# Optimization experiments

Hardware: AMD Instinct MI355X
Metric: run time of the kernel (lower is better)

Reference implementation:

```python
"""Hybrid bidirectional encoder trunk (2 layers) applied to two request groups with shared weights.

Layer 0 (even): macaron half-SwiGLU -> [Conformer conv module | Hyena-2 bidirectional long conv] as parallel
                channel groups (one combined input projection, one output projection) -> macaron half-SwiGLU.
Layer 1 (odd):  macaron half-SwiGLU -> windowed GQA (+-128 tokens, ALiBi, per-head sink logit) -> macaron half-SwiGLU.
Every sub-layer: RMSNorm pre-norm, adaLN shift/scale/gate from a per-sequence conditioning vector. Final RMSNorm.

Inputs:  x_prompt (BATCH, SEQ, D_MODEL), x_sample (DEC_BATCH, DEC_SEQ, D_MODEL),
         c_prompt (BATCH, D_MODEL), c_sample (DEC_BATCH, D_MODEL), weights.
Outputs: (y_prompt (BATCH, SEQ, D_MODEL), y_sample (DEC_BATCH, DEC_SEQ, D_MODEL)).
"""
import math
import jax, jax.numpy as jnp
from jax import lax
import numpy as np

D_MODEL = 1024
BATCH = 2
SEQ = 16384
DEPTH = 2
DEC_BATCH = 1
DEC_SEQ = 16384

N_EVEN = (DEPTH + 1) // 2
N_ODD = DEPTH // 2
N_SUB = 3
D_FF = 2816
EPS = 1e-6
D_A = D_MODEL // 2
CONV_W = 31
D_B = D_MODEL // 2
HY_ORDER = 2
HY_SHORT = 3
HY_EMB = 33
HY_BANDS = (HY_EMB - 1) // 2
HY_HIDDEN = 64
HY_FAST_PCT = 0.3
HY_SLOW_PCT = 1.5
HY_TARGET = 1e-2
D_AB_IN = 2 * D_A + (HY_ORDER + 1) * D_B
N_HEADS = 16
N_KV = 4
GROUP = N_HEADS // N_KV
HEAD_DIM = 64
WINDOW = 128
BLOCK = 128
NEG = -1e30


def rms_norm(x, g):
    xf = x.astype(jnp.float32)
    y = xf * lax.rsqrt(jnp.mean(xf * xf, axis=-1, keepdims=True) + EPS)
    return (y * g.astype(jnp.float32)).astype(x.dtype)


def layer_norm(x, g, b):
    xf = x.astype(jnp.float32)
    mu = jnp.mean(xf, axis=-1, keepdims=True)
    var = jnp.mean(jnp.square(xf - mu), axis=-1, keepdims=True)
    y = (xf - mu) * lax.rsqrt(var + EPS)
    return (y * g.astype(jnp.float32) + b.astype(jnp.float32)).astype(x.dtype)


def modulate(h, shift, scale):
    return h * (1 + scale[:, None, :]) + shift[:, None, :]


def swiglu(h, w_in, w_out):
    g, u = jnp.split(h @ w_in, 2, axis=-1)
    return (jax.nn.silu(g) * u) @ w_out


def depthwise_conv(x, w, b):
    pad = w.shape[0] // 2
    y = lax.conv_general_dilated(
        x, w[:, None, :].astype(x.dtype), window_strides=(1,), padding=[(pad, pad)],
        dimension_numbers=("NWC", "WIO", "NWC"), feature_group_count=x.shape[-1])
    return y + b.astype(x.dtype)


def hyena_filters_freq(L, w1, b1, w2, b2, w3, freq):
    """Implicit two-sided filters for positions 0..L-1, returned as rfft over length 2L: (L+1, ORDER, D_B)."""
    f32 = jnp.float32
    t = jnp.linspace(0.0, 1.0, L, dtype=f32)
    w = 2.0 * math.pi * jnp.arange(L, dtype=f32) / L
    bands = jnp.linspace(1e-4, HY_BANDS - 1, HY_BANDS, dtype=f32)
    fw = w[:, None] * bands[None, :]
    feats = jnp.concatenate([t[:, None], jnp.cos(fw), -jnp.sin(fw)], axis=-1)
    fr = freq.astype(f32)
    h = jnp.sin(fr * (feats @ w1.astype(f32) + b1.astype(f32)))
    h = jnp.sin(fr * (h @ w2.astype(f32) + b2.astype(f32)))
    h = (h @ w3.astype(f32)).reshape(L, 2, HY_ORDER, D_B)
    max_decay = math.log(HY_TARGET) / HY_FAST_PCT
    min_decay = math.log(HY_TARGET) / HY_SLOW_PCT
    deltas = jnp.abs(jnp.linspace(min_decay, max_decay, D_B, dtype=f32))
    h = h * jnp.exp(-t[:, None] * deltas[None, :])[:, None, None, :]
    fwd, bwd = h[:, 0], h[:, 1]
    k = jnp.concatenate([fwd, jnp.zeros((1, HY_ORDER, D_B), f32), bwd[1:][::-1]], axis=0)
    k = k * lax.rsqrt(jnp.sum(k * k, axis=0, keepdims=True) + EPS)
    return jnp.fft.rfft(k, axis=0)


def fft_long_conv(z, k_f, skip):
    L = z.shape[1]
    zf = z.astype(jnp.float32)
    y = jnp.fft.irfft(jnp.fft.rfft(zf, n=2 * L, axis=1) * k_f[None], n=2 * L, axis=1)[:, :L]
    return (y + zf * skip.astype(jnp.float32)).astype(z.dtype)


def conv_hyena_mixer(h, w_in, conv_w, conv_b, ln_g, ln_b, short_w, short_b,
                     hw1, hb1, hw2, hb2, hw3, hfreq, hskip, w_out):
    L = h.shape[1]
    proj = h @ w_in
    a, bp = proj[..., :2 * D_A], proj[..., 2 * D_A:]
    a = jax.nn.glu(a, axis=-1)
    a = jax.nn.silu(layer_norm(depthwise_conv(a, conv_w, conv_b), ln_g, ln_b))
    bp = depthwise_conv(bp, short_w, short_b)
    v, x1, x2 = jnp.split(bp, 3, axis=-1)
    k_f = hyena_filters_freq(L, hw1, hb1, hw2, hb2, hw3, hfreq)
    z = x1 * fft_long_conv(v, k_f[:, 0], hskip[0])
    z = x2 * fft_long_conv(z, k_f[:, 1], hskip[1])
    return jnp.concatenate([a, z], axis=-1) @ w_out


def alibi_slopes():
    return np.asarray([2.0 ** (-8.0 * (i + 1) / N_HEADS) for i in range(N_HEADS)], np.float32)


def window_attention(h, w_qkv, sink, w_out):
    B, L, _ = h.shape
    nb = L // BLOCK
    qkv = h @ w_qkv
    nq, nk = N_HEADS * HEAD_DIM, N_KV * HEAD_DIM
    q = qkv[..., :nq].reshape(B, nb, BLOCK, N_KV, GROUP, HEAD_DIM)
    k = qkv[..., nq:nq + nk].reshape(B, L, N_KV, HEAD_DIM)
    v = qkv[..., nq + nk:].reshape(B, L, N_KV, HEAD_DIM)

    def band(t):
        tp = jnp.pad(t, ((0, 0), (BLOCK, BLOCK), (0, 0), (0, 0))).reshape(B, nb + 2, BLOCK, N_KV, HEAD_DIM)
        return jnp.concatenate([tp[:, :-2], tp[:, 1:-1], tp[:, 2:]], axis=2)

    kb, vb = band(k), band(v)
    s = jnp.einsum("bnqkgd,bnskd->bnkgqs", q, kb).astype(jnp.float32) * (HEAD_DIM ** -0.5)
    qi = np.arange(BLOCK)[:, None]
    kj = np.arange(3 * BLOCK)[None, :]
    dist = kj - BLOCK - qi
    kpos = (np.arange(nb)[:, None, None] - 1) * BLOCK + kj[None]
    valid = (np.abs(dist)[None] <= WINDOW) & (kpos >= 0) & (kpos < L)
    slopes = jnp.asarray(alibi_slopes()).reshape(N_KV, GROUP)
    bias = -slopes[:, :, None, None] * jnp.asarray(np.abs(dist), jnp.float32)[None, None]
    s = jnp.where(jnp.asarray(valid)[None, :, None, None], s + bias[None, None], NEG)
    snk = sink.astype(jnp.float32).reshape(N_KV, GROUP)[None, None, :, :, None]
    m = jnp.maximum(jnp.max(s, axis=-1), snk)
    p = jnp.exp(s - m[..., None])
    denom = jnp.sum(p, axis=-1) + jnp.exp(snk - m)
    o = jnp.einsum("bnkgqs,bnskd->bnqkgd", p, vb.astype(jnp.float32))
    o = o / jnp.moveaxis(denom, 4, 2)[..., None]
    return o.reshape(B, L, N_HEADS * HEAD_DIM).astype(h.dtype) @ w_out


def trunk(x, c, ada_w, ada_b, norm_g, ffn_w_in, ffn_w_out, final_g,
          ab_w_in, conv_w, conv_b, conv_ln_g, conv_ln_b, hy_short_w, hy_short_b,
          hy_w1, hy_b1, hy_w2, hy_b2, hy_w3, hy_freq, hy_skip, ab_w_out,
          attn_w_qkv, attn_sink, attn_w_out):
    cs = jax.nn.silu(c)
    for i in range(DEPTH):
        mod = cs @ ada_w[i] + ada_b[i]
        sh1, sc1, g1, sh2, sc2, g2, sh3, sc3, g3 = jnp.split(mod, 3 * N_SUB, axis=-1)
        h = modulate(rms_norm(x, norm_g[i, 0]), sh1, sc1)
        x = x + 0.5 * g1[:, None, :] * swiglu(h, ffn_w_in[i, 0], ffn_w_out[i, 0])
        h = modulate(rms_norm(x, norm_g[i, 1]), sh2, sc2)
        j = i // 2
        if i % 2 == 0:
            y = conv_hyena_mixer(h, ab_w_in[j], conv_w[j], conv_b[j], conv_ln_g[j], conv_ln_b[j],
                                 hy_short_w[j], hy_short_b[j], hy_w1[j], hy_b1[j], hy_w2[j], hy_b2[j],
                                 hy_w3[j], hy_freq[j], hy_skip[j], ab_w_out[j])
        else:
            y = window_attention(h, attn_w_qkv[j], attn_sink[j], attn_w_out[j])
        x = x + g2[:, None, :] * y
        h = modulate(rms_norm(x, norm_g[i, 2]), sh3, sc3)
        x = x + 0.5 * g3[:, None, :] * swiglu(h, ffn_w_in[i, 1], ffn_w_out[i, 1])
    return rms_norm(x, final_g)


def setup_inputs(seed: int = 0) -> dict:
    key = jax.random.key(seed)
    ks = iter(jax.random.split(key, 40))
    f32 = jnp.float32

    def nrm(shape, scale):
        return jax.random.normal(next(ks), shape, f32) * scale

    D = D_MODEL
    return {
        "x_prompt": nrm((BATCH, SEQ, D), 1.0),
        "x_sample": nrm((DEC_BATCH, DEC_SEQ, D), 1.0),
        "c_prompt": nrm((BATCH, D), 1.0),
        "c_sample": nrm((DEC_BATCH, D), 1.0),
        "ada_w": nrm((DEPTH, D, 3 * N_SUB * D), 0.02),
        "ada_b": nrm((DEPTH, 3 * N_SUB * D), 0.02),
        "norm_g": 1.0 + nrm((DEPTH, N_SUB, D), 0.05),
        "ffn_w_in": nrm((DEPTH, 2, D, 2 * D_FF), D ** -0.5),
        "ffn_w_out": nrm((DEPTH, 2, D_FF, D), D_FF ** -0.5),
        "final_g": 1.0 + nrm((D,), 0.05),
        "ab_w_in": nrm((N_EVEN, D, D_AB_IN), D ** -0.5),
        "conv_w": nrm((N_EVEN, CONV_W, D_A), CONV_W ** -0.5),
        "conv_b": nrm((N_EVEN, D_A), 0.02),
        "conv_ln_g": 1.0 + nrm((N_EVEN, D_A), 0.05),
        "conv_ln_b": nrm((N_EVEN, D_A), 0.02),
        "hy_short_w": nrm((N_EVEN, HY_SHORT, (HY_ORDER + 1) * D_B), HY_SHORT ** -0.5),
        "hy_short_b": nrm((N_EVEN, (HY_ORDER + 1) * D_B), 0.02),
        "hy_w1": nrm((N_EVEN, HY_EMB, HY_HIDDEN), HY_EMB ** -0.5),
        "hy_b1": nrm((N_EVEN, HY_HIDDEN), 0.1),
        "hy_w2": nrm((N_EVEN, HY_HIDDEN, HY_HIDDEN), HY_HIDDEN ** -0.5),
        "hy_b2": nrm((N_EVEN, HY_HIDDEN), 0.1),
        "hy_w3": nrm((N_EVEN, HY_HIDDEN, 2 * HY_ORDER * D_B), HY_HIDDEN ** -0.5),
        "hy_freq": 1.0 + nrm((N_EVEN, HY_HIDDEN), 0.1),
        "hy_skip": nrm((N_EVEN, HY_ORDER, D_B), 0.1),
        "ab_w_out": nrm((N_EVEN, D_A + D_B, D), (D_A + D_B) ** -0.5),
        "attn_w_qkv": nrm((N_ODD, D, (N_HEADS + 2 * N_KV) * HEAD_DIM), D ** -0.5),
        "attn_sink": nrm((N_ODD, N_HEADS), 0.5),
        "attn_w_out": nrm((N_ODD, N_HEADS * HEAD_DIM, D), (N_HEADS * HEAD_DIM) ** -0.5),
    }


def reference(x_prompt, x_sample, c_prompt, c_sample, ada_w, ada_b, norm_g, ffn_w_in, ffn_w_out,
              final_g, ab_w_in, conv_w, conv_b, conv_ln_g, conv_ln_b, hy_short_w, hy_short_b,
              hy_w1, hy_b1, hy_w2, hy_b2, hy_w3, hy_freq, hy_skip, ab_w_out,
              attn_w_qkv, attn_sink, attn_w_out):
    y_prompt = trunk(x_prompt, c_prompt, ada_w, ada_b, norm_g, ffn_w_in, ffn_w_out, final_g,
                     ab_w_in, conv_w, conv_b, conv_ln_g, conv_ln_b, hy_short_w, hy_short_b,
                     hy_w1, hy_b1, hy_w2, hy_b2, hy_w3, hy_freq, hy_skip, ab_w_out,
                     attn_w_qkv, attn_sink, attn_w_out)
    y_sample = trunk(x_sample, c_sample, ada_w, ada_b, norm_g, ffn_w_in, ffn_w_out, final_g,
                     ab_w_in, conv_w, conv_b, conv_ln_g, conv_ln_b, hy_short_w, hy_short_b,
                     hy_w1, hy_b1, hy_w2, hy_b2, hy_w3, hy_freq, hy_skip, ab_w_out,
                     attn_w_qkv, attn_sink, attn_w_out)
    return (y_prompt, y_sample)
```

## Files before the change

kernel.hip:

```cpp
#include <hip/hip_runtime.h>
#include <hip/hip_cooperative_groups.h>
#include <cstdio>
namespace cg = cooperative_groups;

#ifndef PM
#define PM 0xffff
#endif
#define EN(b) ((PM >> (b)) & 1)
#ifndef RM
#define RM 0
#endif
#define REP(b) for (int rep_ = 0; rep_ < 1 + ((RM >> (b)) & 1); ++rep_)
#ifndef N_LAUNCH_MODE
#define N_LAUNCH_MODE 1
#endif

#define LAS __attribute__((address_space(3)))
typedef unsigned short bf16_t;
typedef short bf16x8 __attribute__((ext_vector_type(8)));
typedef float f32x4 __attribute__((ext_vector_type(4)));
typedef float f32x16 __attribute__((ext_vector_type(16)));
typedef unsigned u32x4 __attribute__((ext_vector_type(4)));
typedef unsigned u32x2 __attribute__((ext_vector_type(2)));
typedef __bf16 bf16x2v __attribute__((ext_vector_type(2)));
// ... 203 lines not shown
#undef PG8_WAIT_L
#undef PG8_BAR
#undef PG8_SCHED
}
}

struct EpiSwiglu {
    static constexpr bool PERM = true;
    bf16_t* O;
    __device__ __forceinline__ void operator()(const f32x4 (&acc)[2][2][4][2], const pg8::Unit& u, int wr, int wc, int fr, int fq) const {
        const int row0 = u.pm * 256 + wr * 64 + fr, col0 = u.pn * 128 + wc * 32 + 8 * fq;
#pragma unroll
        for (int ai = 0; ai < 2; ++ai)
#pragma unroll
            for (int m = 0; m < 4; ++m) {
                bf16_t* rowp = O + (size_t)(row0 + ai * 128 + m * 16) * DFF + col0;
                float v[8];
#pragma unroll
                for (int n = 0; n < 2; ++n)
#pragma unroll
                    for (int j = 0; j < 4; ++j) { const float gg = acc[ai][0][m][n][j], uu = acc[ai][1][m][n][j]; v[n * 4 + j] = gg * fsigmoid(gg) * uu; }
                u32x4 w; w.x = pk_bf16(v[0], v[1]); w.y = pk_bf16(v[2], v[3]); w.z = pk_bf16(v[4], v[5]); w.w = pk_bf16(v[6], v[7]);
                *(u32x4*)rowp = w;
            }
    }
};
struct EpiBf16 {
    static constexpr bool PERM = true;
    bf16_t* O; int ldc;
    __device__ __forceinline__ void operator()(const f32x4 (&acc)[2][2][4][2], const pg8::Unit& u, int wr, int wc, int fr, int fq) const {
        const int row0 = u.pm * 256 + wr * 64 + fr, col0 = u.pn * 256 + wc * 32 + 8 * fq;
#pragma unroll
        for (int ai = 0; ai < 2; ++ai)
#pragma unroll
            for (int m = 0; m < 4; ++m) {
                bf16_t* rowp = O + (size_t)(row0 + ai * 128 + m * 16) * ldc + col0;
#pragma unroll
                for (int bj = 0; bj < 2; ++bj) {
                    const f32x4 v0 = acc[ai][bj][m][0], v1 = acc[ai][bj][m][1];
                    u32x4 w; w.x = pk_bf16(v0[0], v0[1]); w.y = pk_bf16(v0[2], v0[3]); w.z = pk_bf16(v1[0], v1[1]); w.w = pk_bf16(v1[2], v1[3]);
                    *(u32x4*)(rowp + bj * 128) = w;
                }
            }
    }
};
struct EpiProj {
    static constexpr bool PERM = true;
    bf16_t* Oa; bf16_t* ObT;
    __device__ __forceinline__ void operator()(const f32x4 (&acc)[2][2][4][2], const pg8::Unit& u, int wr, int wc, int fr, int fq) const {
        const int row0 = u.pm * 256 + wr * 64 + fr;
        if (u.pn < 4) {
            const int col0 = u.pn * 256 + wc * 32 + 8 * fq;
#pragma unroll
            for (int ai = 0; ai < 2; ++ai)
#pragma unroll
                for (int m = 0; m < 4; ++m) {
                    bf16_t* rowp = Oa + (size_t)(row0 + ai * 128 + m * 16) * 1024 + col0;
#pragma unroll
                    for (int bj = 0; bj < 2; ++bj) {
                        const f32x4 v0 = acc[ai][bj][m][0], v1 = acc[ai][bj][m][1];
                        u32x4 w; w.x = pk_bf16(v0[0], v0[1]); w.y = pk_bf16(v0[2], v0[3]); w.z = pk_bf16(v1[0], v1[1]); w.w = pk_bf16(v1[2], v1[3]);
                        *(u32x4*)(rowp + bj * 128) = w;
                    }
                }
        } else {
            const int seq = (u.pm * 256) >> 14;
            const int c0 = (u.pn - 4) * 256 + wc * 32 + 8 * fq;
#pragma unroll
            for (int ai = 0; ai < 2; ++ai)
#pragma unroll
                for (int m = 0; m < 4; ++m) {
                    const int nn = (row0 + ai * 128 + m * 16) & (L - 1);
#pragma unroll
                    for (int bj = 0; bj < 2; ++bj)
#pragma unroll
                        for (int n = 0; n < 2; ++n)
#pragma unroll
                            for (int j = 0; j < 4; ++j)
                                ObT[((size_t)(seq * 1536 + c0 + bj * 128 + 4 * n + j) << 14) + nn] = f2bf(acc[ai][bj][m][n][j]);
                }
        }
    }
};
struct EpiResid {
    static constexpr bool PERM = false;
    const float* xs0; const float* xs1; float* out; const float* gate; float scale;
    __device__ __forceinline__ void operator()(const f32x4 (&acc)[2][2][4][2], const pg8::Unit& u, int wr, int wc, int fr, int fq) const {
        const int row0 = u.pm * 256 + wr * 64 + fr, col0 = u.pn * 256 + wc * 32 + 4 * fq;
        const int seq = (u.pm * 256) >> 14;
        const float* srcb = (seq < 2 ? xs0 + (size_t)row0 * 1024 : xs1 + (size_t)(row0 - 32768) * 1024) + col0;
        float* dstb = out + (size_t)row0 * 1024 + col0;
        const float* gb = gate + seq * 9216 + col0;
#pragma unroll
        for (int bj = 0; bj < 2; ++bj)
#pragma unroll
            for (int n = 0; n < 2; ++n) {
                const f32x4 gv = *(const f32x4*)(gb + bj * 128 + n * 16) * scale;
#pragma unroll
                for (int ai = 0; ai < 2; ++ai) {
#pragma unroll
                    for (int m = 0; m < 4; ++m) {
                        const size_t off = (size_t)(ai * 128 + m * 16) * 1024 + bj * 128 + n * 16;
                        *(f32x4*)(dstb + off) = *(const f32x4*)(srcb + off) + gv * acc[ai][bj][m][n];
                    }
                    asm volatile("" ::: "memory");
                }
            }
    }
};

__device__ void convert_weights(const Args& a, LAS float* tile) {
    const int tid = opaque_tid();
    unsigned char* ws = a.ws;
    for (int ti = blockIdx.x; ti < 9984; ti += gridDim.x) {
        const float* src; bf16_t* dst; int K, N, mode = 0, lt;
        if (ti < 5632) { const int mi = ti / 1408; lt = ti % 1408; src = a.in[7] + (size_t)mi * 1024 * 5632; dst = (bf16_t*)(ws + WS_WIN) + (size_t)mi * 5632 * 1024; K = 1024; N = 5632; mode = 1; }
        else if (ti < 8448) { const int mi = (ti - 5632) / 704; lt = (ti - 5632) % 704; src = a.in[8] + (size_t)mi * 2816 * 1024; dst = (bf16_t*)(ws + WS_WOUT) + (size_t)mi * 1024 * 2816; K = 2816; N = 1024; }
        else if (ti < 9088) { lt = ti - 8448; src = a.in[10]; dst = (bf16_t*)(ws + WS_WABIN); K = 1024; N = 2560; }
        else if (ti < 9344) { lt = ti - 9088; src = a.in[24]; dst = (bf16_t*)(ws + WS_WABOUT); K = 1024; N = 1024; }
        else if (ti < 9728) { lt = ti - 9344; src = a.in[25]; dst = (bf16_t*)(ws + WS_WQKV); K = 1024; N = 1536; }
        else { lt = ti - 9728; src = a.in[27]; dst = (bf16_t*)(ws + WS_WATTO); K = 1024; N = 1024; }
        const int nkt = K / 64;
        const int kt = lt % nkt, ntp = lt / nkt;
        const int k0 = kt * 64, np0 = ntp * 64;
        int n0 = np0;
        if (mode == 1) { const int pn = np0 >> 8, bj = (np0 >> 7) & 1, c0 = np0 & 127; n0 = bj * DFF + 128 * pn + c0; }
        __syncthreads();
#pragma unroll
        for (int i = 0; i < 8; ++i) { const int k = (tid >> 6) + 8 * i, n = tid & 63; tile[k * 65 + n] = src[(size_t)(k0 + k) * N + n0 + n]; }
        __syncthreads();
        const int nn = tid >> 3, kk = (tid & 7) * 8;
        float v[8];
#pragma unroll
        for (int j = 0; j < 8; ++j) v[j] = tile[(kk + j) * 65 + nn];
        u32x4 w; w.x = pk_bf16(v[0], v[1]); w.y = pk_bf16(v[2], v[3]); w.z = pk_bf16(v[4], v[5]); w.w = pk_bf16(v[6], v[7]);
        *(u32x4*)(dst + (size_t)(np0 + nn) * K + k0 + kk) = w;
    }
    __syncthreads();
}

__device__ void ada_phase(const Args& a, LAS float* lf) {
    const int tid = opaque_tid(), lane = tid & 63, w = tid >> 6;
    LAS float* cs = lf; LAS float* red = lf + 3072;
    float* mod = (float*)(a.ws + WS_MOD);
    __syncthreads();
    for (int i = tid; i < 3072; i += 512) { const int s = i >> 10, k = i & 1023; const float c = s < 2 ? a.in[2][s * 1024 + k] : a.in[3][k]; cs[i] = c * fsigmoid(c); }
    __syncthreads();
    for (int item = blockIdx.x; item < 288; item += gridDim.x) {
        const int layer = item / 144, cgp = item % 144, col = cgp * 64 + lane;
        const float* W = a.in[4] + (size_t)layer * 1024 * 9216 + col;
        float a0 = 0.f, a1 = 0.f, a2 = 0.f;
#pragma unroll 8
        for (int k = w * 128; k < w * 128 + 128; ++k) { const float wv = W[(size_t)k * 9216]; a0 += cs[k] * wv; a1 += cs[1024 + k] * wv; a2 += cs[2048 + k] * wv; }
        red[(w * 3 + 0) * 64 + lane] = a0; red[(w * 3 + 1) * 64 + lane] = a1; red[(w * 3 + 2) * 64 + lane] = a2;
        __syncthreads();
        if (tid < 192) { const int s = tid >> 6; float sum = 0.f;
#pragma unroll
            for (int ww = 0; ww < 8; ++ww) sum += red[(ww * 3 + s) * 64 + lane];
            mod[(size_t)(layer * 3 + s) * 9216 + cgp * 64 + lane] = sum + a.in[5][layer * 9216 + cgp * 64 + lane]; }
        __syncthreads();
    }
}

__device__ void filter_phase(const Args& a, LAS float* lf) {
    const int tid = opaque_tid();
    LAS float* feats = lf;
    LAS float* h1 = lf + 64 * 33;
    LAS float* h2T = h1 + 64 * 65;
    const float* w1 = a.in[17]; const float* b1 = a.in[18]; const float* w2 = a.in[19]; const float* b2 = a.in[20]; const float* w3 = a.in[21]; const float* fr = a.in[22];
    half_t* KT = (half_t*)(a.ws + WS_KT);
    for (int item = blockIdx.x; item < 256; item += gridDim.x) {
        const int p0 = item * 64;
        __syncthreads();
        for (int idx = tid; idx < 64 * 33; idx += 512) {
            const int pos = idx / 33, f = idx % 33, n = p0 + pos; float v;
            if (f == 0) v = (float)n / (float)(L - 1);
            else { const int b = (f - 1) & 15; const double band = 1e-4 + (double)b * ((15.0 - 1e-4) / 15.0); double rev = (double)n * band / (double)L; rev -= floor(rev);
                   v = (f <= 16) ? __builtin_amdgcn_cosf((float)rev) : -__builtin_amdgcn_sinf((float)rev); }
            feats[idx] = v;
        }
        __syncthreads();
        { const int pos = tid >> 3, j0 = (tid & 7) * 8; float acc[8];
#pragma unroll
          for (int j = 0; j < 8; ++j) acc[j] = b1[j0 + j];
#pragma unroll 3
          for (int f = 0; f < 33; ++f) { const float x = feats[pos * 33 + f];
#pragma unroll
              for (int j = 0; j < 8; ++j) acc[j] += x * w1[f * 64 + j0 + j]; }
#pragma unroll
          for (int j = 0; j < 8; ++j) h1[pos * 65 + j0 + j] = hw_sin(fr[j0 + j] * acc[j]); }
        __syncthreads();
        { const int pos = tid >> 3, j0 = (tid & 7) * 8; float acc[8];
#pragma unroll
          for (int j = 0; j < 8; ++j) acc[j] = b2[j0 + j];
#pragma unroll 4
          for (int i = 0; i < 64; ++i) { const float x = h1[pos * 65 + i];
#pragma unroll
              for (int j = 0; j < 8; ++j) acc[j] += x * w2[i * 64 + j0 + j]; }
#pragma unroll
          for (int j = 0; j < 8; ++j) h2T[(j0 + j) * 64 + pos] = hw_sin(fr[j0 + j] * acc[j]); }
        __syncthreads();
        const int col0 = tid * 4;
        const int dir = col0 >> 10, ord = (col0 >> 9) & 1, ch0 = col0 & 511;
#pragma unroll 1
        for (int chunk = 0; chunk < 4; ++chunk) {
            float acc[16][4];
#pragma unroll
            for (int p = 0; p < 16; ++p)
#pragma unroll
                for (int c = 0; c < 4; ++c) acc[p][c] = 0.f;
#pragma unroll 2
            for (int j = 0; j < 64; ++j) {
                const f32x4 wv = *(const f32x4*)(w3 + j * 2048 + col0);
                f32x4 hv[4];
#pragma unroll
                for (int q = 0; q < 4; ++q) hv[q] = *(const LAS f32x4*)(h2T + j * 64 + chunk * 16 + q * 4);
#pragma unroll
                for (int p = 0; p < 16; ++p)
#pragma unroll
                    for (int c = 0; c < 4; ++c) acc[p][c] += hv[p >> 2][p & 3] * wv[c];
            }
#pragma unroll
            for (int c = 0; c < 4; ++c) {
                const int ch = ch0 + c;
                const float delta = 3.0701134573253945f + (float)ch * (12.280453829301578f / 511.0f);
                half_t* dstp = KT + ((size_t)((ord * 512 + ch) * 2 + dir) << 14) + p0 + chunk * 16;
                unsigned pk[8];
#pragma unroll
                for (int p = 0; p < 16; p += 2) {
                    const float t0 = (float)(p0 + chunk * 16 + p) / (float)(L - 1), t1 = (float)(p0 + chunk * 16 + p + 1) / (float)(L - 1);
                    const half_t x0 = (half_t)(acc[p][c] * __expf(-t0 * delta)), x1 = (half_t)(acc[p + 1][c] * __expf(-t1 * delta));
                    pk[p >> 1] = (unsigned)__builtin_bit_cast(unsigned short, x0) | ((unsigned)__builtin_bit_cast(unsigned short, x1) << 16);
                }
                *(u32x4*)dstp = (u32x4){pk[0], pk[1], pk[2], pk[3]};
                *(u32x4*)(dstp + 8) = (u32x4){pk[4], pk[5], pk[6], pk[7]};
            }
        }
    }
    __syncthreads();
}

__device__ void norm_phase(const float* xs0, const float* xs1, const float* g, const float* sh, const float* sc, bf16_t* h) {
    const int tid_ = opaque_tid(); const int lane = tid_ & 63, w = tid_ >> 6;
    f32x4 gg[4];
#pragma unroll
    for (int i = 0; i < 4; ++i) gg[i] = *(const f32x4*)(g + i * 256 + lane * 4);
    for (int row = blockIdx.x * 8 + w; row < T; row += gridDim.x * 8) {
        const int seq = row >> 14;
        const float* xr = seq < 2 ? xs0 + (size_t)row * 1024 : xs1 + (size_t)(row - 32768) * 1024;
        f32x4 v[4]; float ss = 0.f;
#pragma unroll
        for (int i = 0; i < 4; ++i) { v[i] = *(const f32x4*)(xr + i * 256 + lane * 4); ss += v[i][0] * v[i][0] + v[i][1] * v[i][1] + v[i][2] * v[i][2] + v[i][3] * v[i][3]; }
#pragma unroll
        for (int o = 32; o > 0; o >>= 1) ss += __shfl_xor(ss, o);
        const float rstd = rsqrtf(ss * (1.0f / 1024.0f) + EPS);
#pragma unroll
        for (int i = 0; i < 4; ++i) {
            const int col = i * 256 + lane * 4;
            const f32x4 s1 = *(const f32x4*)(sc + seq * 9216 + col), s0 = *(const f32x4*)(sh + seq * 9216 + col);
            const f32x4 y = v[i] * rstd * gg[i] * (s1 + 1.0f) + s0;
            u32x2 o; o.x = pk_bf16(y[0], y[1]); o.y = pk_bf16(y[2], y[3]);
            *(u32x2*)(h + (size_t)row * 1024 + col) = o;
        }
    }
}
__device__ void final_norm_phase(float* x, const float* g) {
    const int tid_ = opaque_tid(); const int lane = tid_ & 63, w = tid_ >> 6;
    f32x4 gg[4];
#pragma unroll
    for (int i = 0; i < 4; ++i) gg[i] = *(const f32x4*)(g + i * 256 + lane * 4);
    for (int row = blockIdx.x * 8 + w; row < T; row += gridDim.x * 8) {
        float* xr = x + (size_t)row * 1024;
        f32x4 v[4]; float ss = 0.f;
#pragma unroll
        for (int i = 0; i < 4; ++i) { v[i] = *(const f32x4*)(xr + i * 256 + lane * 4); ss += v[i][0] * v[i][0] + v[i][1] * v[i][1] + v[i][2] * v[i][2] + v[i][3] * v[i][3]; }
#pragma unroll
        for (int o = 32; o > 0; o >>= 1) ss += __shfl_xor(ss, o);
        const float rstd = rsqrtf(ss * (1.0f / 1024.0f) + EPS);
#pragma unroll
        for (int i = 0; i < 4; ++i) *(f32x4*)(xr + i * 256 + lane * 4) = v[i] * rstd * gg[i];
    }
}

__device__ void conva_phase(const Args& a, const bf16_t* pa, bf16_t* cat, LAS unsigned char* lds) {
    const int tid = opaque_tid(), lane = tid & 63, w = tid >> 6;
    LAS bf16_t* glu = (LAS bf16_t*)lds;
    LAS float* stage = (LAS float*)(lds + 94 * 512 * 2);
    const float* cw = a.in[11]; const float* cb = a.in[12]; const float* lg = a.in[13]; const float* lb = a.in[14];
    float wt[31];
#pragma unroll
    for (int j = 0; j < 31; ++j) wt[j] = cw[j * 512 + tid];
    const float bias = cb[tid];
    float lgv[8], lbv[8];
#pragma unroll
    for (int i = 0; i < 8; ++i) { lgv[i] = lg[lane + 64 * i]; lbv[i] = lb[lane + 64 * i]; }
    for (int tile = blockIdx.x; tile < 768; tile += gridDim.x) {
        const int seq = tile >> 8, t0 = (tile & 255) * 64;
        __syncthreads();
        for (int idx = tid; idx < 94 * 64; idx += 512) {
            const int r = idx >> 6, cc = idx & 63, t = t0 - 15 + r;
            u32x4 res = (u32x4){0u, 0u, 0u, 0u};
            if (t >= 0 && t < L) {
                const bf16_t* rp = pa + (size_t)(seq * L + t) * 1024 + cc * 8;
                const u32x4 x1 = *(const u32x4*)rp, x2 = *(const u32x4*)(rp + 512);
#pragma unroll
                for (int q = 0; q < 4; ++q) res[q] = pk_bf16(bf_lo(x1[q]) * fsigmoid(bf_lo(x2[q])), bf_hi(x1[q]) * fsigmoid(bf_hi(x2[q])));
            }
            *(LAS u32x4*)(glu + r * 512 + cc * 8) = res;
        }
        __syncthreads();
        for (int chunk = 0; chunk < 8; ++chunk) {
            float o[8];
#pragma unroll
            for (int tt = 0; tt < 8; ++tt) o[tt] = bias;
#pragma unroll
            for (int i = 0; i < 38; ++i) {
                const float x = bf2f(glu[(chunk * 8 + i) * 512 + tid]);
#pragma unroll
                for (int tt = 0; tt < 8; ++tt) { const int j = i - tt; if (j >= 0 && j < 31) o[tt] += wt[j] * x; }
            }
#pragma unroll
            for (int tt = 0; tt < 8; ++tt) stage[tt * 512 + tid] = o[tt];
            __syncthreads();
            {
                float v[8]; float s = 0.f;
#pragma unroll
                for (int i = 0; i < 8; ++i) { v[i] = stage[w * 512 + lane + 64 * i]; s += v[i]; }
#pragma unroll
                for (int of = 32; of > 0; of >>= 1) s += __shfl_xor(s, of);
                const float mean = s * (1.0f / 512.0f);
                float q = 0.f;
#pragma unroll
                for (int i = 0; i < 8; ++i) { const float d = v[i] - mean; q += d * d; }
#pragma unroll
                for (int of = 32; of > 0; of >>= 1) q += __shfl_xor(q, of);
                const float rstd = rsqrtf(q * (1.0f / 512.0f) + EPS);
                bf16_t* op = cat + (size_t)(seq * L + t0 + chunk * 8 + w) * 1024;
#pragma unroll
                for (int i = 0; i < 8; ++i) { const float y = (v[i] - mean) * rstd * lgv[i] + lbv[i]; op[lane + 64 * i] = f2bf(y * fsigmoid(y)); }
            }
            __syncthreads();
        }
    }
    __syncthreads();
}

typedef float v2 __attribute__((ext_vector_type(2)));
__device__ __forceinline__ int fphys(int i) { return i + ((i >> 6) << 2); }
struct C2 { v2 r, i; };
__device__ __forceinline__ C2 cmul2(const C2& a, const C2& b) { C2 o; o.r = a.r * b.r - a.i * b.i; o.i = a.r * b.i + a.i * b.r; return o; }
__device__ __forceinline__ C2 cmulc(const C2& a, float cr, float ci) { C2 o; o.r = a.r * cr - a.i * ci; o.i = a.r * ci + a.i * cr; return o; }
template <bool INV> __device__ __forceinline__ void bf4(C2& a, C2& b, C2& c, C2& d) {
    C2 t0, t1, t2, e, t3;
    t0.r = a.r + c.r; t0.i = a.i + c.i; t1.r = a.r - c.r; t1.i = a.i - c.i; t2.r = b.r + d.r; t2.i = b.i + d.i; e.r = b.r - d.r; e.i = b.i - d.i;
    if (INV) { t3.r = -e.i; t3.i = e.r; } else { t3.r = e.i; t3.i = -e.r; }
    a.r = t0.r + t2.r; a.i = t0.i + t2.i; b.r = t1.r + t3.r; b.i = t1.i + t3.i; c.r = t0.r - t2.r; c.i = t0.i - t2.i; d.r = t1.r - t3.r; d.i = t1.i - t3.i;
}
template <bool INV, int K16> __device__ __forceinline__ C2 mulc16(const C2& a) {
    constexpr float cs[10] = {1.0f, 0.92387953251128674f, 0.70710678118654752f, 0.38268343236508977f, 0.0f, -0.38268343236508977f, -0.70710678118654752f, -0.92387953251128674f, -1.0f, -0.92387953251128674f};
    constexpr float sn[10] = {0.0f, 0.38268343236508977f, 0.70710678118654752f, 0.92387953251128674f, 1.0f, 0.92387953251128674f, 0.70710678118654752f, 0.38268343236508977f, 0.0f, -0.38268343236508977f};
    if (K16 == 4) { C2 o; if (INV) { o.r = -a.i; o.i = a.r; } else { o.r = a.i; o.i = -a.r; } return o; }
    return cmulc(a, cs[K16], INV ? sn[K16] : -sn[K16]);
}
// ... 272 lines not shown
    for (int item = blockIdx.x; item < 1536; item += gridDim.x) {
        const int kvh = item & 3, qb = (item >> 2) & 127, seq = item >> 9;
        const int kb0 = qb * 128 - 128;
        __syncthreads();
        for (int idx = tid; idx < 384 * 8; idx += 512) {
            const int key = idx % 384, dc = idx / 384, kpos = kb0 + key;
            u32x4 kv = (u32x4){0u, 0u, 0u, 0u}, vv = (u32x4){0u, 0u, 0u, 0u};
            if (kpos >= 0 && kpos < L) { const bf16_t* rp = qkv + (size_t)(seq * L + kpos) * 1536 + kvh * 64 + dc * 8; kv = *(const u32x4*)(rp + 1024); vv = *(const u32x4*)(rp + 1280); }
            *(LAS u32x4*)(Ks + key * 72 + dc * 8) = kv;
#pragma unroll
            for (int i = 0; i < 8; ++i) VT[(dc * 8 + i) * 392 + key] = (bf16_t)((vv[i >> 1] >> (16 * (i & 1))) & 0xffffu);
        }
        __syncthreads();
        for (int uu = 0; uu < 2; ++uu) {
            const int u = w + 8 * uu, g = u >> 2, qs = u & 3, h = kvh * 4 + g, q0 = qb * 128 + 32 * qs;
            bf16x8 qf[4];
            const bf16_t* qp = qkv + (size_t)(seq * L + q0 + l31) * 1536 + h * 64 + 8 * hh;
#pragma unroll
            for (int ks = 0; ks < 4; ++ks) qf[ks] = *(const bf16x8*)(qp + 16 * ks);
            const float slope = exp2f(-0.5f * (float)(h + 1));
            float m = sink[h], lsum = 1.0f;
            f32x16 O0, O1;
#pragma unroll
            for (int r = 0; r < 16; ++r) { O0[r] = 0.f; O1[r] = 0.f; }
#pragma unroll 1
            for (int kt = 0; kt < 9; ++kt) {
                const int kl0 = 32 * qs + 32 * kt;
                f32x16 S;
#pragma unroll
                for (int r = 0; r < 16; ++r) S[r] = 0.f;
#pragma unroll
                for (int ks = 0; ks < 4; ++ks) { const bf16x8 af = *(const LAS bf16x8*)(Ks + (kl0 + l31) * 72 + 16 * ks + 8 * hh); S = __builtin_amdgcn_mfma_f32_32x32x16_bf16(af, qf[ks], S, 0, 0, 0); }
                float p[16]; float mt = -1e30f;
#pragma unroll
                for (int r = 0; r < 16; ++r) {
                    const int i = 8 * (r >> 2) + 4 * hh + (r & 3);
                    const int dist = 32 * kt + i - l31 - 128, kpos = q0 - 128 + 32 * kt + i;
                    const int ad = dist < 0 ? -dist : dist;
                    const bool valid = (ad <= 128) && (kpos >= 0) && (kpos < L);
                    p[r] = valid ? (S[r] * 0.125f - slope * (float)ad) : -1e30f;
                    mt = fmaxf(mt, p[r]);
                }
                mt = fmaxf(mt, __shfl_xor(mt, 32));
                const float mnew = fmaxf(m, mt), alpha = __expf(m - mnew);
                float rs = 0.f;
#pragma unroll
                for (int r = 0; r < 16; ++r) { p[r] = __expf(p[r] - mnew); rs += p[r]; }
                rs += __shfl_xor(rs, 32);
                lsum = lsum * alpha + rs; m = mnew;
#pragma unroll
                for (int r = 0; r < 16; ++r) { O0[r] *= alpha; O1[r] *= alpha; }
#pragma unroll
                for (int kk = 0; kk < 2; ++kk) {
                    u32x4 pw; pw.x = pk_bf16(p[8 * kk], p[8 * kk + 1]); pw.y = pk_bf16(p[8 * kk + 2], p[8 * kk + 3]); pw.z = pk_bf16(p[8 * kk + 4], p[8 * kk + 5]); pw.w = pk_bf16(p[8 * kk + 6], p[8 * kk + 7]);
                    const bf16x8 pf = __builtin_bit_cast(bf16x8, pw);
#pragma unroll
                    for (int dt = 0; dt < 2; ++dt) {
                        const LAS bf16_t* vp = VT + (32 * dt + l31) * 392 + kl0 + 16 * kk + 4 * hh;
                        const u32x2 lo = *(const LAS u32x2*)vp, hi = *(const LAS u32x2*)(vp + 8);
                        const bf16x8 vf = __builtin_bit_cast(bf16x8, (u32x4){lo.x, lo.y, hi.x, hi.y});
                        if (dt == 0) O0 = __builtin_amdgcn_mfma_f32_32x32x16_bf16(vf, pf, O0, 0, 0, 0);
                        else O1 = __builtin_amdgcn_mfma_f32_32x32x16_bf16(vf, pf, O1, 0, 0, 0);
                    }
                }
            }
            const float inv = 1.0f / lsum;
            bf16_t* op = ao + (size_t)(seq * L + q0 + l31) * 1024 + h * 64 + 4 * hh;
#pragma unroll
            for (int b = 0; b < 4; ++b) {
                u32x2 o0; o0.x = pk_bf16(O0[4 * b] * inv, O0[4 * b + 1] * inv); o0.y = pk_bf16(O0[4 * b + 2] * inv, O0[4 * b + 3] * inv);
                u32x2 o1; o1.x = pk_bf16(O1[4 * b] * inv, O1[4 * b + 1] * inv); o1.y = pk_bf16(O1[4 * b + 2] * inv, O1[4 * b + 3] * inv);
                *(u32x2*)(op + 8 * b) = o0; *(u32x2*)(op + 32 + 8 * b) = o1;
            }
        }
    }
    __syncthreads();
}

__global__ void __launch_bounds__(512, 2) mega(Args a) {
    extern __shared__ __attribute__((aligned(16))) unsigned char lds_raw[];
    LAS unsigned char* lds = (LAS unsigned char*)lds_raw;
    unsigned char* ws = a.ws;
    const int lo = a.ph_lo, hi = a.ph_hi;
    float* X = a.out;
    const float* mod = (const float*)(ws + WS_MOD);
    bf16_t* H = (bf16_t*)(ws + WS_H);
    bf16_t* ACT = (bf16_t*)(ws + WS_ACT);
    bf16_t* PBT = ACT;
    bf16_t* PA = (bf16_t*)(ws + WS_ACT + PBT_BYTES);
    const int G = gridDim.x, bx = blockIdx.x;
    volatile LAS unsigned* bst = (volatile LAS unsigned*)(lds + LDS_BYTES - 16);
    if (threadIdx.x < 4) bst[threadIdx.x] = 0u;
    __syncthreads();
    const XcdBarrier xbar = xcd_barrier_post((unsigned*)(ws + WS_BAR), bst);
#define GSYNC() xcd_barrier(xbar)
#define IN(k) (lo <= (k) && (k) < hi)
#define SEAM(k) do { if (IN(k) && IN((k) + 1)) { GSYNC(); if ((RM >> 15) & 1) GSYNC(); } } while (0)
    int ph = 0;
    if (IN(0)) REP(0) { if (EN(0)) convert_weights(a, (LAS float*)lds); if (EN(1)) ada_phase(a, (LAS float*)lds); if (EN(2)) filter_phase(a, (LAS float*)lds); }
    if (IN(0) && IN(1)) cg::this_grid().sync();
    ph = 1;
#pragma unroll 1
    for (int layer = 0; layer < 2; ++layer) {
        const float* ml = mod + (size_t)layer * 3 * 9216;
        const float* ng = a.in[6] + layer * 3 * 1024;
#pragma unroll 1
        for (int sub = 0; sub < 3; ++sub) {
            const bool first = (layer == 0 && sub == 0);
            const float* xs0 = first ? a.in[0] : X; const float* xs1 = first ? a.in[1] : X + (size_t)32768 * 1024;
            const float* shp = ml + (3 * sub) * 1024; const float* scp = shp + 1024; const float* gp = shp + 2048;
            if (EN(3) && IN(ph)) REP(3) norm_phase(xs0, xs1, ng + sub * 1024, shp, scp, H);
            SEAM(ph); ++ph;
            if (sub != 1) {
                const int fi = layer * 2 + (sub == 2 ? 1 : 0);
                if (EN(4) && IN(ph)) REP(4) { pg8::Gemm g{H, (const bf16_t*)(ws + WS_WIN) + (size_t)fi * 5632 * 1024, T, 5632, 1024}; pg8::StaticOrder S; S.init(T, 5632, G, bx);
                    EpiSwiglu E{ACT}; pg8::gemm_phase<EpiSwiglu>(lds, g, S, E); }
                SEAM(ph); ++ph;
                if (EN(5) && IN(ph)) { pg8::Gemm g{ACT, (const bf16_t*)(ws + WS_WOUT) + (size_t)fi * 1024 * 2816, T, 1024, DFF}; pg8::StaticOrder S; S.init(T, 1024, G, bx);
                    EpiResid E{xs0, xs1, X, gp, 0.5f}; pg8::gemm_phase<EpiResid>(lds, g, S, E); }
                SEAM(ph); ++ph;
            } else if (layer == 0) {
                if (EN(6) && IN(ph)) REP(6) { pg8::Gemm g{H, (const bf16_t*)(ws + WS_WABIN), T, 2560, 1024}; pg8::StaticOrder S; S.init(T, 2560, G, bx);
                    EpiProj E{PA, PBT}; pg8::gemm_phase<EpiProj>(lds, g, S, E); }
                SEAM(ph); ++ph;
                if (IN(ph)) { if (EN(7)) REP(7) conva_phase(a, PA, H, lds); GSYNC(); if ((RM >> 8) & 1) fft_phase<true>(a, PBT, lds); if (EN(8)) fft_phase<false>(a, PBT, lds); }
                SEAM(ph); ++ph;
                if (EN(9) && IN(ph)) REP(9) ztrans_phase(PBT, H, lds);
                SEAM(ph); ++ph;
                if (EN(5) && IN(ph)) { pg8::Gemm g{H, (const bf16_t*)(ws + WS_WABOUT), T, 1024, 1024}; pg8::StaticOrder S; S.init(T, 1024, G, bx);
                    EpiResid E{xs0, xs1, X, gp, 1.0f}; pg8::gemm_phase<EpiResid>(lds, g, S, E); }
                SEAM(ph); ++ph;
            } else {
                if (EN(10) && IN(ph)) REP(10) { pg8::Gemm g{H, (const bf16_t*)(ws + WS_WQKV), T, 1536, 1024}; pg8::StaticOrder S; S.init(T, 1536, G, bx);
                    EpiBf16 E{ACT, 1536}; pg8::gemm_phase<EpiBf16>(lds, g, S, E); }
                SEAM(ph); ++ph;
                if (EN(11) && IN(ph)) REP(11) attn_phase(a, ACT, H, lds);
                SEAM(ph); ++ph;
                if (EN(5) && IN(ph)) { pg8::Gemm g{H, (const bf16_t*)(ws + WS_WATTO), T, 1024, 1024}; pg8::StaticOrder S; S.init(T, 1024, G, bx);
                    EpiResid E{xs0, xs1, X, gp, 1.0f}; pg8::gemm_phase<EpiResid>(lds, g, S, E); }
                SEAM(ph); ++ph;
            }
        }
    }
    if (EN(12) && IN(ph)) final_norm_phase(X, a.in[9]);
#undef IN
#undef SEAM
}

extern "C" void kernel_launch(void* const* d_in, const int* in_sizes, int n_in, void* d_out, int out_size, void* d_ws, size_t ws_size, hipStream_t stream) {
    static int grid = 0;
    if (grid == 0) {
        int dev = 0, cus = 0, per_cu = 0;
        (void)hipGetDevice(&dev);
        (void)hipDeviceGetAttribute(&cus, hipDeviceAttributeMultiprocessorCount, dev);
        (void)hipFuncSetAttribute((const void*)mega, hipFuncAttributeMaxDynamicSharedMemorySize, LDS_BYTES);
        (void)hipOccupancyMaxActiveBlocksPerMultiprocessor(&per_cu, (const void*)mega, 512, LDS_BYTES);
        if (per_cu < 1) per_cu = 1;
        grid = cus * per_cu;
        if (grid > 256) grid = 256;
        if (ws_size < WS_END) { fprintf(stderr, "workspace too small: %zu < %zu\n", ws_size, (size_t)WS_END); grid = -1; }
    }
    if (grid < 0) return;
    Args a{};
    for (int i = 0; i < 28; ++i) a.in[i] = (const float*)d_in[i];
    a.out = (float*)d_out; a.ws = (unsigned char*)d_ws;
    (void)hipMemsetAsync((unsigned char*)d_ws + WS_BAR, 0, XCD_BAR_WORDS * 4, stream);
#if N_LAUNCH_MODE == 1
    a.ph_lo = 0; a.ph_hi = NPH;
    void* args[] = {&a};
    hipError_t e = hipLaunchCooperativeKernel((const void*)mega, dim3(grid), dim3(512), args, LDS_BYTES, stream);
    if (e != hipSuccess) fprintf(stderr, "cooperative launch failed: %s (grid %d)\n", hipGetErrorString(e), grid);
#else
    for (int p = 0; p < NPH; ++p) { a.ph_lo = p; a.ph_hi = p + 1; hipLaunchKernelGGL(mega, dim3(grid), dim3(512), LDS_BYTES, stream, a); }
#endif
}
```

Measured before the change: 5.781 ms.

## Store residual stream in bf16 workspace instead of fp32 output buffer

New measurement: 5.471 ms. 5.4% less time.

```diff
diff --git a/kernel.hip b/kernel.hip
--- a/kernel.hip
+++ b/kernel.hip
@@ -309,30 +309,31 @@
         }
     }
 };
-struct EpiResid {
-    static constexpr bool PERM = false;
-    const float* xs0; const float* xs1; float* out; const float* gate; float scale;
+template <bool SRC_F32> struct EpiResid {
+    static constexpr bool PERM = true;
+    const float* xs0; const float* xs1; const bf16_t* xbs; bf16_t* xbo; const float* gate; float scale;
     __device__ __forceinline__ void operator()(const f32x4 (&acc)[2][2][4][2], const pg8::Unit& u, int wr, int wc, int fr, int fq) const {
-        const int row0 = u.pm * 256 + wr * 64 + fr, col0 = u.pn * 256 + wc * 32 + 4 * fq;
+        const int row0 = u.pm * 256 + wr * 64 + fr, col0 = u.pn * 256 + wc * 32 + 8 * fq;
         const int seq = (u.pm * 256) >> 14;
-        const float* srcb = (seq < 2 ? xs0 + (size_t)row0 * 1024 : xs1 + (size_t)(row0 - 32768) * 1024) + col0;
-        float* dstb = out + (size_t)row0 * 1024 + col0;
         const float* gb = gate + seq * 9216 + col0;
-#pragma unroll
-        for (int bj = 0; bj < 2; ++bj)
-#pragma unroll
-            for (int n = 0; n < 2; ++n) {
-                const f32x4 gv = *(const f32x4*)(gb + bj * 128 + n * 16) * scale;
-#pragma unroll
-                for (int ai = 0; ai < 2; ++ai) {
-#pragma unroll
-                    for (int m = 0; m < 4; ++m) {
-                        const size_t off = (size_t)(ai * 128 + m * 16) * 1024 + bj * 128 + n * 16;
-                        *(f32x4*)(dstb + off) = *(const f32x4*)(srcb + off) + gv * acc[ai][bj][m][n];
-                    }
-                    asm volatile("" ::: "memory");
+        const float* sf = (seq < 2 ? xs0 + (size_t)row0 * 1024 : xs1 + (size_t)(row0 - 32768) * 1024) + col0;
+        const size_t ob = (size_t)row0 * 1024 + col0;
+#pragma unroll
+        for (int bj = 0; bj < 2; ++bj) {
+            const f32x4 g0 = *(const f32x4*)(gb + bj * 128) * scale, g1 = *(const f32x4*)(gb + bj * 128 + 4) * scale;
+#pragma unroll
+            for (int ai = 0; ai < 2; ++ai)
+#pragma unroll
+                for (int m = 0; m < 4; ++m) {
+                    const size_t off = (size_t)(ai * 128 + m * 16) * 1024 + bj * 128;
+                    f32x4 x0, x1;
+                    if (SRC_F32) { x0 = *(const f32x4*)(sf + off); x1 = *(const f32x4*)(sf + off + 4); }
+                    else { const u32x4 q = *(const u32x4*)(xbs + ob + off); x0 = (f32x4){bf_lo(q.x), bf_hi(q.x), bf_lo(q.y), bf_hi(q.y)}; x1 = (f32x4){bf_lo(q.z), bf_hi(q.z), bf_lo(q.w), bf_hi(q.w)}; }
+                    const f32x4 y0 = x0 + g0 * acc[ai][bj][m][0], y1 = x1 + g1 * acc[ai][bj][m][1];
+                    u32x4 w; w.x = pk_bf16(y0[0], y0[1]); w.y = pk_bf16(y0[2], y0[3]); w.z = pk_bf16(y1[0], y1[1]); w.w = pk_bf16(y1[2], y1[3]);
+                    *(u32x4*)(xbo + ob + off) = w;
                 }
-            }
+        }
     }
 };
 
@@ -467,45 +468,62 @@
     __syncthreads();
 }
 
-__device__ void norm_phase(const float* xs0, const float* xs1, const float* g, const float* sh, const float* sc, bf16_t* h) {
+template <bool SRC_F32> __device__ void norm_phase(const float* xs0, const float* xs1, const bf16_t* xb, const float* g, const float* sh, const float* sc, bf16_t* h) {
     const int tid_ = opaque_tid(); const int lane = tid_ & 63, w = tid_ >> 6;
-    f32x4 gg[4];
-#pragma unroll
-    for (int i = 0; i < 4; ++i) gg[i] = *(const f32x4*)(g + i * 256 + lane * 4);
+    f32x4 gg[2][2];
+#pragma unroll
+    for (int i = 0; i < 2; ++i) { gg[i][0] = *(const f32x4*)(g + i * 512 + lane * 8); gg[i][1] = *(const f32x4*)(g + i * 512 + lane * 8 + 4); }
     for (int row = blockIdx.x * 8 + w; row < T; row += gridDim.x * 8) {
         const int seq = row >> 14;
-        const float* xr = seq < 2 ? xs0 + (size_t)row * 1024 : xs1 + (size_t)(row - 32768) * 1024;
-        f32x4 v[4]; float ss = 0.f;
-#pragma unroll
-        for (int i = 0; i < 4; ++i) { v[i] = *(const f32x4*)(xr + i * 256 + lane * 4); ss += v[i][0] * v[i][0] + v[i][1] * v[i][1] + v[i][2] * v[i][2] + v[i][3] * v[i][3]; }
+        f32x4 v[2][2]; float ss = 0.f;
+        if (SRC_F32) {
+            const float* xr = seq < 2 ? xs0 + (size_t)row * 1024 : xs1 + (size_t)(row - 32768) * 1024;
+#pragma unroll
+            for (int i = 0; i < 2; ++i) { v[i][0] = *(const f32x4*)(xr + i * 512 + lane * 8); v[i][1] = *(const f32x4*)(xr + i * 512 + lane * 8 + 4); }
+        } else {
+#pragma unroll
+            for (int i = 0; i < 2; ++i) { const u32x4 q = *(const u32x4*)(xb + (size_t)row * 1024 + i * 512 + lane * 8);
+                v[i][0] = (f32x4){bf_lo(q.x), bf_hi(q.x), bf_lo(q.y), bf_hi(q.y)}; v[i][1] = (f32x4){bf_lo(q.z), bf_hi(q.z), bf_lo(q.w), bf_hi(q.w)}; }
+        }
+#pragma unroll
+        for (int i = 0; i < 2; ++i)
+#pragma unroll
+            for (int k = 0; k < 2; ++k) ss += v[i][k][0] * v[i][k][0] + v[i][k][1] * v[i][k][1] + v[i][k][2] * v[i][k][2] + v[i][k][3] * v[i][k][3];
 #pragma unroll
         for (int o = 32; o > 0; o >>= 1) ss += __shfl_xor(ss, o);
         const float rstd = rsqrtf(ss * (1.0f / 1024.0f) + EPS);
 #pragma unroll
-        for (int i = 0; i < 4; ++i) {
-            const int col = i * 256 + lane * 4;
-            const f32x4 s1 = *(const f32x4*)(sc + seq * 9216 + col), s0 = *(const f32x4*)(sh + seq * 9216 + col);
-            const f32x4 y = v[i] * rstd * gg[i] * (s1 + 1.0f) + s0;
-            u32x2 o; o.x = pk_bf16(y[0], y[1]); o.y = pk_bf16(y[2], y[3]);
-            *(u32x2*)(h + (size_t)row * 1024 + col) = o;
-        }
-    }
-}
-__device__ void final_norm_phase(float* x, const float* g) {
+        for (int i = 0; i < 2; ++i) {
+            const int col = i * 512 + lane * 8;
+            f32x4 y[2];
+#pragma unroll
+            for (int k = 0; k < 2; ++k) { const f32x4 s1 = *(const f32x4*)(sc + seq * 9216 + col + 4 * k), s0 = *(const f32x4*)(sh + seq * 9216 + col + 4 * k); y[k] = v[i][k] * rstd * gg[i][k] * (s1 + 1.0f) + s0; }
+            u32x4 o; o.x = pk_bf16(y[0][0], y[0][1]); o.y = pk_bf16(y[0][2], y[0][3]); o.z = pk_bf16(y[1][0], y[1][1]); o.w = pk_bf16(y[1][2], y[1][3]);
+            *(u32x4*)(h + (size_t)row * 1024 + col) = o;
+        }
+    }
+}
+__device__ void final_norm_phase(const bf16_t* xb, float* out, const float* g) {
     const int tid_ = opaque_tid(); const int lane = tid_ & 63, w = tid_ >> 6;
-    f32x4 gg[4];
-#pragma unroll
-    for (int i = 0; i < 4; ++i) gg[i] = *(const f32x4*)(g + i * 256 + lane * 4);
+    f32x4 gg[2][2];
+#pragma unroll
+    for (int i = 0; i < 2; ++i) { gg[i][0] = *(const f32x4*)(g + i * 512 + lane * 8); gg[i][1] = *(const f32x4*)(g + i * 512 + lane * 8 + 4); }
     for (int row = blockIdx.x * 8 + w; row < T; row += gridDim.x * 8) {
-        float* xr = x + (size_t)row * 1024;
-        f32x4 v[4]; float ss = 0.f;
-#pragma unroll
-        for (int i = 0; i < 4; ++i) { v[i] = *(const f32x4*)(xr + i * 256 + lane * 4); ss += v[i][0] * v[i][0] + v[i][1] * v[i][1] + v[i][2] * v[i][2] + v[i][3] * v[i][3]; }
+        f32x4 v[2][2]; float ss = 0.f;
+#pragma unroll
+        for (int i = 0; i < 2; ++i) { const u32x4 q = *(const u32x4*)(xb + (size_t)row * 1024 + i * 512 + lane * 8);
+            v[i][0] = (f32x4){bf_lo(q.x), bf_hi(q.x), bf_lo(q.y), bf_hi(q.y)}; v[i][1] = (f32x4){bf_lo(q.z), bf_hi(q.z), bf_lo(q.w), bf_hi(q.w)}; }
+#pragma unroll
+        for (int i = 0; i < 2; ++i)
+#pragma unroll
+            for (int k = 0; k < 2; ++k) ss += v[i][k][0] * v[i][k][0] + v[i][k][1] * v[i][k][1] + v[i][k][2] * v[i][k][2] + v[i][k][3] * v[i][k][3];
 #pragma unroll
         for (int o = 32; o > 0; o >>= 1) ss += __shfl_xor(ss, o);
         const float rstd = rsqrtf(ss * (1.0f / 1024.0f) + EPS);
 #pragma unroll
-        for (int i = 0; i < 4; ++i) *(f32x4*)(xr + i * 256 + lane * 4) = v[i] * rstd * gg[i];
+        for (int i = 0; i < 2; ++i)
+#pragma unroll
+            for (int k = 0; k < 2; ++k) *(f32x4*)(out + (size_t)row * 1024 + i * 512 + lane * 8 + 4 * k) = v[i][k] * rstd * gg[i][k];
     }
 }
 
@@ -944,9 +962,9 @@
     LAS unsigned char* lds = (LAS unsigned char*)lds_raw;
     unsigned char* ws = a.ws;
     const int lo = a.ph_lo, hi = a.ph_hi;
-    float* X = a.out;
+    bf16_t* XB = (bf16_t*)(ws + WS_H);
     const float* mod = (const float*)(ws + WS_MOD);
-    bf16_t* H = (bf16_t*)(ws + WS_H);
+    bf16_t* H = (bf16_t*)a.out;
     bf16_t* ACT = (bf16_t*)(ws + WS_ACT);
     bf16_t* PBT = ACT;
     bf16_t* PA = (bf16_t*)(ws + WS_ACT + PBT_BYTES);
@@ -969,9 +987,9 @@
 #pragma unroll 1
         for (int sub = 0; sub < 3; ++sub) {
             const bool first = (layer == 0 && sub == 0);
-            const float* xs0 = first ? a.in[0] : X; const float* xs1 = first ? a.in[1] : X + (size_t)32768 * 1024;
+            const float* xs0 = a.in[0]; const float* xs1 = a.in[1];
             const float* shp = ml + (3 * sub) * 1024; const float* scp = shp + 1024; const float* gp = shp + 2048;
-            if (EN(3) && IN(ph)) REP(3) norm_phase(xs0, xs1, ng + sub * 1024, shp, scp, H);
+            if (EN(3) && IN(ph)) REP(3) { if (first) norm_phase<true>(xs0, xs1, XB, ng + sub * 1024, shp, scp, H); else norm_phase<false>(xs0, xs1, XB, ng + sub * 1024, shp, scp, H); }
             SEAM(ph); ++ph;
             if (sub != 1) {
                 const int fi = layer * 2 + (sub == 2 ? 1 : 0);
@@ -979,7 +997,7 @@
                     EpiSwiglu E{ACT}; pg8::gemm_phase<EpiSwiglu>(lds, g, S, E); }
                 SEAM(ph); ++ph;
                 if (EN(5) && IN(ph)) { pg8::Gemm g{ACT, (const bf16_t*)(ws + WS_WOUT) + (size_t)fi * 1024 * 2816, T, 1024, DFF}; pg8::StaticOrder S; S.init(T, 1024, G, bx);
-                    EpiResid E{xs0, xs1, X, gp, 0.5f}; pg8::gemm_phase<EpiResid>(lds, g, S, E); }
+                    if (first) { EpiResid<true> E{xs0, xs1, XB, XB, gp, 0.5f}; pg8::gemm_phase<EpiResid<true>>(lds, g, S, E); } else { EpiResid<false> E{xs0, xs1, XB, XB, gp, 0.5f}; pg8::gemm_phase<EpiResid<false>>(lds, g, S, E); } }
                 SEAM(ph); ++ph;
             } else if (layer == 0) {
                 if (EN(6) && IN(ph)) REP(6) { pg8::Gemm g{H, (const bf16_t*)(ws + WS_WABIN), T, 2560, 1024}; pg8::StaticOrder S; S.init(T, 2560, G, bx);
@@ -990,7 +1008,7 @@
                 if (EN(9) && IN(ph)) REP(9) ztrans_phase(PBT, H, lds);
                 SEAM(ph); ++ph;
                 if (EN(5) && IN(ph)) { pg8::Gemm g{H, (const bf16_t*)(ws + WS_WABOUT), T, 1024, 1024}; pg8::StaticOrder S; S.init(T, 1024, G, bx);
-                    EpiResid E{xs0, xs1, X, gp, 1.0f}; pg8::gemm_phase<EpiResid>(lds, g, S, E); }
+                    EpiResid<false> E{xs0, xs1, XB, XB, gp, 1.0f}; pg8::gemm_phase<EpiResid<false>>(lds, g, S, E); }
                 SEAM(ph); ++ph;
             } else {
                 if (EN(10) && IN(ph)) REP(10) { pg8::Gemm g{H, (const bf16_t*)(ws + WS_WQKV), T, 1536, 1024}; pg8::StaticOrder S; S.init(T, 1536, G, bx);
@@ -999,12 +1017,12 @@
                 if (EN(11) && IN(ph)) REP(11) attn_phase(a, ACT, H, lds);
                 SEAM(ph); ++ph;
                 if (EN(5) && IN(ph)) { pg8::Gemm g{H, (const bf16_t*)(ws + WS_WATTO), T, 1024, 1024}; pg8::StaticOrder S; S.init(T, 1024, G, bx);
-                    EpiResid E{xs0, xs1, X, gp, 1.0f}; pg8::gemm_phase<EpiResid>(lds, g, S, E); }
+                    EpiResid<false> E{xs0, xs1, XB, XB, gp, 1.0f}; pg8::gemm_phase<EpiResid<false>>(lds, g, S, E); }
                 SEAM(ph); ++ph;
             }
         }
     }
-    if (EN(12) && IN(ph)) final_norm_phase(X, a.in[9]);
+    if (EN(12) && IN(ph)) final_norm_phase(XB, a.out, a.in[9]);
 #undef IN
 #undef SEAM
 }
```
